# Optimization experiments

Measured on AMD Instinct MI355X. Metric: run time of the kernel, lower is better.

The kernel has to match this reference:

```python
"""Hybrid streaming-encoder trunk: DEPTH layers, each
  x += 1/2 * postnorm(SwiGLU(prenorm(x)))                       (macaron FFN #1)
  x += postnorm(W_o( sig(g_A)*P_A(GLU(S5(u))) + sig(g_B)*P_B(ChunkAttn(q,k,v)) ))
  x += 1/2 * postnorm(SwiGLU(prenorm(x)))                       (macaron FFN #2)
where u, q, k, v, g_A, g_B all come from ONE combined input projection of the
prenormed residual stream. All mixing is chunk-causal with CHUNK=64.
Input x: (BATCH, SEQ, D_MODEL) float32. Output: (BATCH, SEQ, D_MODEL).
"""
import math
import jax, jax.numpy as jnp
from jax import lax

D_MODEL = 1024
BATCH = 16
SEQ = 4096
DEPTH = 4

CHUNK = 64
SSM_WIDTH = D_MODEL // 2
SSM_GROUP = 16
SSM_GROUPS = SSM_WIDTH // SSM_GROUP
SSM_STATE = 64
DT_MIN = 1e-3
DT_MAX = 1e-1
ATT_WIDTH = D_MODEL // 2
ATT_HEAD_DIM = 64
ATT_HEADS = ATT_WIDTH // ATT_HEAD_DIM
LEFT_CHUNKS = 8
BAND = (LEFT_CHUNKS + 1) * CHUNK
MAX_REL = 128
N_REL = 2 * MAX_REL + 1
D_FF = ((8 * D_MODEL // 3 + 127) // 128) * 128
IN_WIDTH = SSM_WIDTH + 3 * ATT_WIDTH + 2 * D_MODEL
RMS_EPS = 1e-6
MASK_VALUE = -1e30


def rmsnorm(x, g):
    xf = x.astype(jnp.float32)
    y = xf * lax.rsqrt(jnp.mean(xf * xf, axis=-1, keepdims=True) + RMS_EPS)
    return (y * g.astype(jnp.float32)).astype(x.dtype)


def swiglu(h, w_gate, w_up, w_down):
    return (jax.nn.silu(h @ w_gate) * (h @ w_up)) @ w_down


def s5_scan(u, lam_re, lam_im, log_dt, b_re, b_im, c_re, c_im, d_skip):
    """u: (B,S,SSM_WIDTH). Complex diagonal SSM per group, ZOH discretised.
    lam_*: (G,P); log_dt: (G,); b_*: (G,P,H); c_*: (G,H,P); d_skip: (G,H)."""
    dtype = u.dtype
    bsz, seq, _ = u.shape
    f32 = jnp.float32
    uf = u.astype(f32).reshape(bsz, seq, SSM_GROUPS, SSM_GROUP)
    lr, li = lam_re.astype(f32), lam_im.astype(f32)
    dt = jnp.exp(log_dt.astype(f32))[:, None]
    mag = jnp.exp(lr * dt)
    ang = li * dt
    ab_re, ab_im = mag * jnp.cos(ang), mag * jnp.sin(ang)
    nr, ni = ab_re - 1.0, ab_im
    den = lr * lr + li * li
    f_re = (nr * lr + ni * li) / den
    f_im = (ni * lr - nr * li) / den
    br, bi = b_re.astype(f32), b_im.astype(f32)
    bb_re = f_re[..., None] * br - f_im[..., None] * bi
    bb_im = f_re[..., None] * bi + f_im[..., None] * br
    bu_re = jnp.einsum('bsgh,gph->bsgp', uf, bb_re)
    bu_im = jnp.einsum('bsgh,gph->bsgp', uf, bb_im)
    a_re = jnp.broadcast_to(ab_re, (1, seq, SSM_GROUPS, SSM_STATE))
    a_im = jnp.broadcast_to(ab_im, (1, seq, SSM_GROUPS, SSM_STATE))

    def combine(left, right):
        la_re, la_im, lb_re, lb_im = left
        ra_re, ra_im, rb_re, rb_im = right
        return (ra_re * la_re - ra_im * la_im,
                ra_re * la_im + ra_im * la_re,
                ra_re * lb_re - ra_im * lb_im + rb_re,
                ra_re * lb_im + ra_im * lb_re + rb_im)

    _, _, s_re, s_im = lax.associative_scan(combine, (a_re, a_im, bu_re, bu_im), axis=1)
    y = (jnp.einsum('bsgp,ghp->bsgh', s_re, c_re.astype(f32))
         - jnp.einsum('bsgp,ghp->bsgh', s_im, c_im.astype(f32))
         + d_skip.astype(f32) * uf)
    return y.reshape(bsz, seq, SSM_WIDTH).astype(dtype)


def chunk_attention(q, k, v, rel_bias):
    """q,k,v: (B,S,H,Dh); rel_bias: (H,N_REL). Each chunk attends to itself
    and the previous LEFT_CHUNKS chunks. Returns (B,S,H*Dh)."""
    bsz, seq = q.shape[0], q.shape[1]
    n_chunks = seq // CHUNK
    pad = LEFT_CHUNKS * CHUNK
    kp = jnp.pad(k, ((0, 0), (pad, 0), (0, 0), (0, 0)))
    vp = jnp.pad(v, ((0, 0), (pad, 0), (0, 0), (0, 0)))
    qc = q.reshape(bsz, n_chunks, CHUNK, ATT_HEADS, ATT_HEAD_DIM).transpose(1, 0, 2, 3, 4)
    rel = (jnp.arange(CHUNK)[:, None] + pad) - jnp.arange(BAND)[None, :]
    rel_idx = jnp.clip(rel, -MAX_REL, MAX_REL) + MAX_REL
    bias = rel_bias.astype(jnp.float32)[:, rel_idx]
    scale = ATT_HEAD_DIM ** -0.5

    def one_chunk(args):
        c, q_blk = args
        start = c * CHUNK
        k_band = lax.dynamic_slice_in_dim(kp, start, BAND, axis=1)
        v_band = lax.dynamic_slice_in_dim(vp, start, BAND, axis=1)
        s = jnp.einsum('bqhd,bkhd->bhqk', q_blk, k_band).astype(jnp.float32) * scale + bias
        valid = (start - pad + jnp.arange(BAND)) >= 0
        s = jnp.where(valid, s, MASK_VALUE)
        p = jax.nn.softmax(s, axis=-1).astype(v.dtype)
        return jnp.einsum('bhqk,bkhd->bqhd', p, v_band)

    out = lax.map(one_chunk, (jnp.arange(n_chunks), qc))
    return out.transpose(1, 0, 2, 3, 4).reshape(bsz, seq, ATT_WIDTH)


def hybrid_mixer(h, w_in, lam_re, lam_im, log_dt, b_re, b_im, c_re, c_im, d_skip,
                 w_glu_val, w_glu_gate, w_out_ssm, rel_bias, w_out_att, w_o):
    bsz, seq, _ = h.shape
    proj = h @ w_in
    o1 = SSM_WIDTH
    o2 = o1 + ATT_WIDTH
    o3 = o2 + ATT_WIDTH
    o4 = o3 + ATT_WIDTH
    o5 = o4 + D_MODEL
    u, q, k, v, g_a, g_b = jnp.split(proj, [o1, o2, o3, o4, o5], axis=-1)
    y_a = jax.nn.gelu(s5_scan(u, lam_re, lam_im, log_dt, b_re, b_im, c_re, c_im, d_skip))
    y_a = ((y_a @ w_glu_val) * jax.nn.sigmoid(y_a @ w_glu_gate)) @ w_out_ssm
    hs = (bsz, seq, ATT_HEADS, ATT_HEAD_DIM)
    y_b = chunk_attention(q.reshape(hs), k.reshape(hs), v.reshape(hs), rel_bias) @ w_out_att
    merged = jax.nn.sigmoid(g_a) * y_a + jax.nn.sigmoid(g_b) * y_b
    return merged @ w_o


def setup_inputs(seed: int = 0) -> dict:
    key = jax.random.key(seed)
    ks = jax.random.split(key, 20)
    f32 = jnp.float32
    L, G, P, H = DEPTH, SSM_GROUPS, SSM_STATE, SSM_GROUP

    def nrm(k, shape, scale):
        return jax.random.normal(k, shape, f32) * scale

    x = jax.random.normal(ks[0], (BATCH, SEQ, D_MODEL), f32)
    norm_gains = 1.0 + nrm(ks[1], (L, 6, D_MODEL), 0.05)
    ffn_w_gate = nrm(ks[2], (L, 2, D_MODEL, D_FF), D_MODEL ** -0.5)
    ffn_w_up = nrm(ks[3], (L, 2, D_MODEL, D_FF), D_MODEL ** -0.5)
    ffn_w_down = nrm(ks[4], (L, 2, D_FF, D_MODEL), D_FF ** -0.5)
    w_in = nrm(ks[5], (L, D_MODEL, IN_WIDTH), D_MODEL ** -0.5)
    lam_re = -0.5 + nrm(ks[6], (L, G, P), 0.01)
    lam_im = jnp.pi * jnp.arange(P, dtype=f32) + nrm(ks[7], (L, G, P), 0.01)
    log_dt = math.log(DT_MIN) + jax.random.uniform(ks[8], (L, G), f32) * (math.log(DT_MAX) - math.log(DT_MIN))
    b_re = nrm(ks[9], (L, G, P, H), (2 * H) ** -0.5)
    b_im = nrm(ks[10], (L, G, P, H), (2 * H) ** -0.5)
    c_re = nrm(ks[11], (L, G, H, P), P ** -0.5)
    c_im = nrm(ks[12], (L, G, H, P), P ** -0.5)
    d_skip = nrm(ks[13], (L, G, H), 1.0)
    w_glu_val = nrm(ks[14], (L, SSM_WIDTH, SSM_WIDTH), SSM_WIDTH ** -0.5)
    w_glu_gate = nrm(ks[15], (L, SSM_WIDTH, SSM_WIDTH), SSM_WIDTH ** -0.5)
    w_out_ssm = nrm(ks[16], (L, SSM_WIDTH, D_MODEL), SSM_WIDTH ** -0.5)
    rel_bias = nrm(ks[17], (L, ATT_HEADS, N_REL), 0.1)
    w_out_att = nrm(ks[18], (L, ATT_WIDTH, D_MODEL), ATT_WIDTH ** -0.5)
    w_o = nrm(ks[19], (L, D_MODEL, D_MODEL), D_MODEL ** -0.5)
    return {"x": x, "norm_gains": norm_gains, "ffn_w_gate": ffn_w_gate,
            "ffn_w_up": ffn_w_up, "ffn_w_down": ffn_w_down, "w_in": w_in,
            "lam_re": lam_re, "lam_im": lam_im, "log_dt": log_dt,
            "b_re": b_re, "b_im": b_im, "c_re": c_re, "c_im": c_im,
            "d_skip": d_skip, "w_glu_val": w_glu_val, "w_glu_gate": w_glu_gate,
            "w_out_ssm": w_out_ssm, "rel_bias": rel_bias, "w_out_att": w_out_att,
            "w_o": w_o}


def reference(x, norm_gains, ffn_w_gate, ffn_w_up, ffn_w_down, w_in,
              lam_re, lam_im, log_dt, b_re, b_im, c_re, c_im, d_skip,
              w_glu_val, w_glu_gate, w_out_ssm, rel_bias, w_out_att, w_o):
    for l in range(DEPTH):
        g = norm_gains[l]
        f1 = swiglu(rmsnorm(x, g[0]), ffn_w_gate[l, 0], ffn_w_up[l, 0], ffn_w_down[l, 0])
        x = x + 0.5 * rmsnorm(f1, g[1])
        m = hybrid_mixer(rmsnorm(x, g[2]), w_in[l], lam_re[l], lam_im[l], log_dt[l],
                         b_re[l], b_im[l], c_re[l], c_im[l], d_skip[l],
                         w_glu_val[l], w_glu_gate[l], w_out_ssm[l],
                         rel_bias[l], w_out_att[l], w_o[l])
        x = x + rmsnorm(m, g[3])
        f2 = swiglu(rmsnorm(x, g[4]), ffn_w_gate[l, 1], ffn_w_up[l, 1], ffn_w_down[l, 1])
        x = x + 0.5 * rmsnorm(f2, g[5])
    return x
```

## Files before the change

kernel.hip:

```cpp
#include <hip/hip_runtime.h>
#include <hip/hip_cooperative_groups.h>
#include <cstdio>
#include <cstdint>
namespace cg = cooperative_groups;

#define LAS __attribute__((address_space(3)))
typedef unsigned short bf16_t;
typedef short bf16x8 __attribute__((ext_vector_type(8)));
typedef short s16x4 __attribute__((ext_vector_type(4)));
typedef float f32x4 __attribute__((ext_vector_type(4)));
typedef float f32x2 __attribute__((ext_vector_type(2)));
typedef float f32x16 __attribute__((ext_vector_type(16)));
typedef unsigned u32x4 __attribute__((ext_vector_type(4)));
typedef unsigned u32x2 __attribute__((ext_vector_type(2)));
typedef __bf16 bf2_t __attribute__((ext_vector_type(2)));
#define DI __device__ __forceinline__

constexpr int NTOK = 65536, DM = 1024, FF = 2816, NL = 4, NGRP = 32, SEQ = 4096;
constexpr float RMS_EPS = 1e-6f;
constexpr int NTHREADS = 512, NWAVES = 8;
constexpr int LDS_BYTES = 131072;

constexpr size_t SZ_WGU = (size_t)5632 * 1024 * 2, SZ_WD = (size_t)1024 * 2816 * 2, SZ_WIN = (size_t)4096 * 1024 * 2;
constexpr size_t SZ_WGL = (size_t)1024 * 512 * 2, SZ_WOUT = (size_t)1024 * 1024 * 2, SZ_WO = (size_t)1024 * 1024 * 2;
constexpr size_t OFF_WGU = 0;
constexpr size_t OFF_WD = OFF_WGU + 8 * SZ_WGU;
constexpr size_t OFF_WIN = OFF_WD + 8 * SZ_WD;
constexpr size_t OFF_WGL = OFF_WIN + 4 * SZ_WIN;
constexpr size_t OFF_WOUT = OFF_WGL + 4 * SZ_WGL;
constexpr size_t OFF_WO = OFF_WOUT + 4 * SZ_WOUT;
constexpr size_t SZ_PW1 = (size_t)65 * 64 * 2 * 4;
constexpr size_t SZ_BB1 = (size_t)64 * 16 * 2 * 4;
constexpr size_t SZ_KE1 = (size_t)64 * 256 * 4;
constexpr size_t OFF_PW = OFF_WO + 4 * SZ_WO;
constexpr size_t OFF_BB = OFF_PW + 128 * SZ_PW1;
constexpr size_t OFF_KERN = OFF_BB + 128 * SZ_BB1;
constexpr size_t OFF_W1 = OFF_KERN + 128 * SZ_KE1;
constexpr size_t OFF_W2 = OFF_W1 + (size_t)32 * 256 * 1024 * 2;
constexpr size_t OFF_XN = OFF_W2 + (size_t)32 * 1024 * 1152 * 2;
constexpr size_t OFF_M1 = OFF_XN + (size_t)NTOK * 1024 * 2;
constexpr size_t OFF_SSP = OFF_M1 + (size_t)NTOK * 1024 * 2;
constexpr size_t OFF_OV = OFF_SSP + (size_t)64 * NTOK * 4;
constexpr size_t OFF_H = OFF_OV;
constexpr size_t OFF_U = OFF_OV;
constexpr size_t OFF_Q = OFF_U + (size_t)32 * 1024 * 1152 * 2;
constexpr size_t OFF_K = OFF_Q + (size_t)NTOK * 512 * 2;
constexpr size_t OFF_VT = OFF_K + (size_t)NTOK * 512 * 2;
constexpr size_t OFF_SB = OFF_VT + (size_t)NTOK * 512 * 2;
constexpr size_t OFF_S = OFF_SB + (size_t)NTOK * 1024 * 2;
constexpr size_t OV_MIX = OFF_S + (size_t)32 * 1024 * 128 * 4 - OFF_OV;
constexpr size_t OV_FFN = (size_t)NTOK * 2816 * 2;
constexpr size_t WS_END = OFF_OV + (OV_MIX > OV_FFN ? OV_MIX : OV_FFN);

DI const char* uni_ptr(const char* p) { const unsigned long long v = (unsigned long long)p; const unsigned lo = __builtin_amdgcn_readfirstlane((unsigned)v), hi = __builtin_amdgcn_readfirstlane((unsigned)(v >> 32)); return (const char*)(((unsigned long long)hi << 32) | lo); }
DI int opaque_tid(int wave_s) { int t = wave_s * 64 + (int)__builtin_amdgcn_mbcnt_hi(~0u, __builtin_amdgcn_mbcnt_lo(~0u, 0u)); asm volatile("" : "+v"(t)); return t; }
DI unsigned pk2(float a, float b) { f32x2 v = {a, b}; bf2_t r = __builtin_convertvector(v, bf2_t); return __builtin_bit_cast(unsigned, r); }
DI float bflo(unsigned u) { return __uint_as_float(u << 16); }
DI float bfhi(unsigned u) { return __uint_as_float(u & 0xffff0000u); }
DI float shx(float v, int lane, int o) { return __int_as_float(__builtin_amdgcn_ds_bpermute((lane ^ o) << 2, __float_as_int(v))); }
DI float wave_sum(float v, int lane) {
#pragma unroll
    for (int o = 1; o < 64; o <<= 1) v += shx(v, lane, o);
    return v;
}
DI float fsigmoid(float x) { return __builtin_amdgcn_rcpf(1.f + __expf(-x)); }
DI float fsilu(float x) { return x * fsigmoid(x); }
DI float fgelu_tanh(float x) { return x * fsigmoid(1.5957691216f * (x + 0.044715f * x * x * x)); }
DI u32x4 pack8(const f32x4 a, const f32x4 b) { u32x4 w; w.x = pk2(a[0], a[1]); w.y = pk2(a[2], a[3]); w.z = pk2(b[0], b[1]); w.w = pk2(b[2], b[3]); return w; }
DI void unpack8(const u32x4 w, f32x4& a, f32x4& b) { a = (f32x4){bflo(w.x), bfhi(w.x), bflo(w.y), bfhi(w.y)}; b = (f32x4){bflo(w.z), bfhi(w.z), bflo(w.w), bfhi(w.w)}; }

namespace pg8 {
constexpr int BM = 256, BK = 64, HALF = 128, HTB = HALF * BK * 2, STAGE_BYTES = 8 * HTB, NXCD = 8, WGM = 8;
DI int lds_byte(int r, int c) { const int st = (r >> 4) * 2 + (c >> 5), rr = r & 15, cc = c & 31, ob = rr * 64 + cc * 2; return st * 1024 + (ob ^ (((ob >> 9) & 1) << 5)); }
DI void stage_rc(int b, int& R, int& C) { const int st = b / 1024, sb = b % 1024, swz = sb ^ (((sb >> 9) & 1) << 5); R = (st >> 1) * 16 + swz / 64; C = (st & 1) * 32 + (swz % 64) / 2; }
DI int perm32(int rho) { const int n = rho >> 4, i = rho & 15; return 8 * (i >> 2) + 4 * n + (i & 3); }

struct Unit { int pm, pn, pb; };
struct Gemm { const char* A; const char* B; int lda, ldb; size_t a_pm, a_pb, b_pn, b_pb; int nt0, ntstep; };
struct Order {
    int nM, nN, nB, nwg, G, c, mode;
    DI void init(int nM_, int nN_, int nB_, int mode_, int G_, int c_) { nM = nM_; nN = nN_; nB = nB_; mode = mode_; nwg = nM * nN * nB; G = G_; c = c_; }
    DI bool next(int i, Unit& u) const {
        const long L = (long)i * G + c; if (L >= nwg) return false;
        if (mode == 0) {
            int wgid = (int)L; { const int q = nwg / NXCD, r = nwg % NXCD, xcd = wgid % NXCD, off = wgid / NXCD; wgid = (xcd < r ? xcd * (q + 1) : r * (q + 1) + (xcd - r) * q) + off; }
            const int nig = WGM * nN, gid = wgid / nig, fm = gid * WGM, gsz = (nM - fm) < WGM ? (nM - fm) : WGM;
            u.pm = fm + ((wgid % nig) % gsz); u.pn = (wgid % nig) / gsz; u.pb = 0;
        } else {
            const int per = nM * nN, l = (int)L; u.pb = l / per; const int rem = l % per; u.pm = rem / nN; int pn = rem % nN;
            if (mode == 2 && (i & 1)) pn = nN - 1 - pn;
            u.pn = pn;
        }
        u.pm = __builtin_amdgcn_readfirstlane(u.pm); u.pn = __builtin_amdgcn_readfirstlane(u.pn); u.pb = __builtin_amdgcn_readfirstlane(u.pb);
        return true;
    }
};

template <class Epi>
DI void gemm_phase(LAS unsigned char* lds, const Gemm g, const Order& S, const Epi& E, int wave_s) {
    const int tid = opaque_tid(wave_s);
    const int wid = __builtin_amdgcn_readfirstlane(tid >> 6), lane = tid & 63, wr = wid >> 2, wc = wid & 3, fr = lane & 15, fq = lane >> 4;
    unsigned voffA[2], voffB[2];
#pragma unroll
    for (int i = 0; i < 2; ++i) { int R, C; stage_rc(tid * 16 + i * 8192, R, C); const int Rb = (R & ~31) + perm32(R & 31);
        voffA[i] = (unsigned)(R * g.lda + C) * 2u; voffB[i] = (unsigned)(Rb * g.ldb + C) * 2u; }
    const size_t kstep = (size_t)(BK * 2);
    const size_t hstepA = (size_t)HALF * g.lda * 2, hstepB = (size_t)HALF * g.ldb * 2;
    const unsigned ldsw = (unsigned)wid * 1024u;
    const int aoff = lds_byte(wr * 64 + fr, fq * 8), boff = lds_byte(wc * 32 + fr, fq * 8);
#define PG8_SA(b, h) (((b) * 2 + (h)) * HTB)
#define PG8_SB(b, h) ((4 + (b) * 2 + (h)) * HTB)
#define PG8_STAGE(bufoff, gbase, voff) do { _Pragma("unroll") for (int _i = 0; _i < 2; ++_i) \
        __builtin_amdgcn_global_load_lds((const unsigned*)((const char*)(gbase) + (voff)[_i]), (LAS unsigned*)(lds + (bufoff) + ldsw + _i * 8192), 16, 0, 0); } while (0)
#define PG8_LDA(dst, b, h) do { _Pragma("unroll") for (int m = 0; m < 4; ++m) _Pragma("unroll") for (int k = 0; k < 2; ++k) dst[m][k] = *(const LAS bf16x8*)(lds + PG8_SA(b, h) + aoff + m * 2048 + k * 1024); } while (0)
#define PG8_LDB(dst, b, h) do { _Pragma("unroll") for (int n = 0; n < 2; ++n) _Pragma("unroll") for (int k = 0; k < 2; ++k) dst[n][k] = *(const LAS bf16x8*)(lds + PG8_SB(b, h) + boff + n * 2048 + k * 1024); } while (0)
#define PG8_MMA(ai, bj, At, Bt) do { __builtin_amdgcn_s_setprio(1); _Pragma("unroll") for (int m = 0; m < 4; ++m) _Pragma("unroll") for (int n = 0; n < 2; ++n) _Pragma("unroll") for (int k = 0; k < 2; ++k) \
        acc[ai][bj][m][n] = __builtin_amdgcn_mfma_f32_16x16x32_bf16(Bt[n][k], At[m][k], acc[ai][bj][m][n], 0, 0, 0); __builtin_amdgcn_s_setprio(0); } while (0)
#define PG8_WAIT_V(n) asm volatile("s_waitcnt vmcnt(" #n ")" ::: "memory")
#define PG8_WAIT_L(n) asm volatile("s_waitcnt lgkmcnt(" #n ")" ::: "memory")
#define PG8_BAR __builtin_amdgcn_s_barrier()
#define PG8_SCHED __builtin_amdgcn_sched_barrier(0)
    Unit cur, nxt; int ui = 0;
    if (!S.next(0, cur)) return;
    f32x4 acc[2][2][4][2];
#pragma unroll
    for (int a = 0; a < 2; ++a)
#pragma unroll
        for (int b = 0; b < 2; ++b)
#pragma unroll
            for (int m = 0; m < 4; ++m)
#pragma unroll
                for (int n = 0; n < 2; ++n) acc[a][b][m][n] = (f32x4){0.f, 0.f, 0.f, 0.f};
    bf16x8 At[4][2], B0[2][2], B1[2][2];
    const char* cA = uni_ptr(g.A + (size_t)cur.pb * g.a_pb + (size_t)cur.pm * g.a_pm);
    const char* cB = uni_ptr(g.B + (size_t)cur.pb * g.b_pb + (size_t)cur.pn * g.b_pn);
    PG8_STAGE(PG8_SB(0, 0), cB, voffB); PG8_STAGE(PG8_SB(0, 1), cB + hstepB, voffB); PG8_STAGE(PG8_SA(0, 0), cA, voffA); PG8_STAGE(PG8_SA(0, 1), cA + hstepA, voffA);
    if (wr == 1) PG8_BAR;
    PG8_WAIT_V(2); PG8_BAR;
    PG8_STAGE(PG8_SB(1, 0), cB + kstep, voffB); PG8_STAGE(PG8_SA(1, 0), cA + kstep, voffA); PG8_STAGE(PG8_SB(1, 1), cB + hstepB + kstep, voffB);
    PG8_WAIT_V(6); PG8_BAR;
    for (;;) {
        const bool has_next = S.next(ui + 1, nxt);
        const char* nA = uni_ptr(has_next ? g.A + (size_t)nxt.pb * g.a_pb + (size_t)nxt.pm * g.a_pm : cA);
        const char* nB = uni_ptr(has_next ? g.B + (size_t)nxt.pb * g.b_pb + (size_t)nxt.pn * g.b_pn : cB);
        const int nt = g.nt0 + g.ntstep * cur.pn;
        for (int t = 0; t < nt; t += 2) {
            const bool last = (t == nt - 2);
            if constexpr (Epi::HAS_MID) { if (t == Epi::TMID) E.mid(acc, cur, wr, wc, fr, fq); }
            const char* a1 = cA + (size_t)(t + 1) * kstep;
            const char* a2 = last ? nA : cA + (size_t)(t + 2) * kstep; const char* b2 = last ? nB : cB + (size_t)(t + 2) * kstep;
            const char* a3 = a2 + kstep; const char* b3 = b2 + kstep;
            PG8_LDB(B0, 0, 0); PG8_LDB(B1, 0, 1); PG8_SCHED; PG8_LDA(At, 0, 0); PG8_STAGE(PG8_SA(1, 1), a1 + hstepA, voffA);
// ... 303 lines not shown
        } else {
            const int j = (kk - 16) >> 1, h0 = ((kk - 16) & 1) * 8;
            if (j <= t) { const float* kp = gKE + (((size_t)g * 64 + (t - j)) * 16 + h) * 16 + h0;
#pragma unroll
                for (int e = 0; e < 8; ++e) v[e] = kp[e];
            } else {
#pragma unroll
                for (int e = 0; e < 8; ++e) v[e] = 0.f;
            }
        }
        u32x4 o; o.x = pk2(v[0], v[1]); o.y = pk2(v[2], v[3]); o.z = pk2(v[4], v[5]); o.w = pk2(v[6], v[7]);
        *(u32x4*)(W2 + (size_t)it * 8) = o;
    }
}

DI void ew_phase(const Params& P, const float* src, bool has_m, float coef, const float* gpost, const float* gpre, int wave_s) {
    const int tid_ = opaque_tid(wave_s), lane = tid_ & 63, wave = __builtin_amdgcn_readfirstlane(tid_ >> 6);
    unsigned char* ws = P.ws; float* xres = P.out;
    const bf16_t* M1 = (const bf16_t*)(ws + OFF_M1); const float* ssp = (const float*)(ws + OFF_SSP); bf16_t* XN = (bf16_t*)(ws + OFF_XN);
    const int gw = blockIdx.x * NWAVES + wave, NGW = gridDim.x * NWAVES;
    for (int row = gw; row < NTOK; row += NGW) {
        f32x4 v[4];
#pragma unroll
        for (int j = 0; j < 4; ++j) v[j] = *(const f32x4*)(src + (size_t)row * 1024 + j * 256 + lane * 4);
        if (has_m) {
            const float sv = ssp[(size_t)lane * NTOK + row];
            const float rstd = __builtin_amdgcn_rsqf(wave_sum(sv, lane) * (1.f / 1024.f) + RMS_EPS) * coef;
#pragma unroll
            for (int j = 0; j < 4; ++j) {
                const u32x2 w = *(const u32x2*)(M1 + (size_t)row * 1024 + j * 256 + lane * 4);
                const f32x4 gp = *(const f32x4*)(gpost + j * 256 + lane * 4);
                const f32x4 mv = {bflo(w.x), bfhi(w.x), bflo(w.y), bfhi(w.y)};
                v[j] += gp * mv * rstd;
            }
        }
#pragma unroll
        for (int j = 0; j < 4; ++j) *(f32x4*)(xres + (size_t)row * 1024 + j * 256 + lane * 4) = v[j];
        if (gpre) {
            float ss = 0.f;
#pragma unroll
            for (int j = 0; j < 4; ++j) ss += (v[j][0] * v[j][0] + v[j][1] * v[j][1]) + (v[j][2] * v[j][2] + v[j][3] * v[j][3]);
            const float rstd2 = __builtin_amdgcn_rsqf(wave_sum(ss, lane) * (1.f / 1024.f) + RMS_EPS);
#pragma unroll
            for (int j = 0; j < 4; ++j) { const f32x4 gq = *(const f32x4*)(gpre + j * 256 + lane * 4); const f32x4 o = v[j] * gq * rstd2;
                u32x2 w; w.x = pk2(o[0], o[1]); w.y = pk2(o[2], o[3]);
                *(u32x2*)(XN + (size_t)row * 1024 + j * 256 + lane * 4) = w; }
        }
    }
}

DI void carry_phase(const Params& P, int l, int wave_s) {
    const int tid_ = opaque_tid(wave_s), lane = tid_ & 63, wave = __builtin_amdgcn_readfirstlane(tid_ >> 6);
    unsigned char* ws = P.ws;
    const float* gPW = (const float*)(ws + OFF_PW) + (size_t)l * 32 * (65 * 64 * 2);
    const float* S = (const float*)(ws + OFF_S); bf16_t* U = (bf16_t*)(ws + OFF_U);
    const int gw = blockIdx.x * NWAVES + wave, NGW = gridDim.x * NWAVES;
    for (int task = gw; task < 512; task += NGW) {
        const int g = task >> 4, b = task & 15, p = lane;
        const float ar = gPW[((size_t)g * 65 + 64) * 128 + p * 2], ai = gPW[((size_t)g * 65 + 64) * 128 + p * 2 + 1];
        float xr = 0.f, xi = 0.f;
        const float* sp = S + ((size_t)g * 1024 + b * 64) * 128; bf16_t* up = U + ((size_t)g * 1024 + b * 64) * 1152;
#pragma unroll 8
        for (int c = 0; c < 64; ++c) {
            up[(size_t)c * 1152 + p] = (bf16_t)(pk2(xr, 0.f) & 0xffff); up[(size_t)c * 1152 + 64 + p] = (bf16_t)(pk2(xi, 0.f) & 0xffff);
            const float sr = sp[c * 128 + p], si = sp[c * 128 + 64 + p];
            const float nr = ar * xr - ai * xi + sr, ni = ar * xi + ai * xr + si;
            xr = nr; xi = ni;
        }
    }
}

DI int crow(int reg, int h) { return (reg & 3) + 8 * (reg >> 2) + 4 * h; }
#define MFMA32(a, b, c) __builtin_amdgcn_mfma_f32_32x32x16_bf16((a), (b), (c), 0, 0, 0)
DI bf16x8 pack_step(const f32x16& x, int s) {
    u32x4 p; p.x = pk2(x[8 * s], x[8 * s + 1]); p.y = pk2(x[8 * s + 2], x[8 * s + 3]); p.z = pk2(x[8 * s + 4], x[8 * s + 5]); p.w = pk2(x[8 * s + 6], x[8 * s + 7]);
    return __builtin_bit_cast(bf16x8, p);
}
DI void attn_phase(const Params& P, int l, LAS unsigned char* lds, int wave_s) {
    const int tid_ = opaque_tid(wave_s), lane = tid_ & 63, wave = __builtin_amdgcn_readfirstlane(tid_ >> 6);
    unsigned char* ws = P.ws;
    const bf16_t* Q = (const bf16_t*)(ws + OFF_Q); const bf16_t* K = (const bf16_t*)(ws + OFF_K); const bf16_t* VT = (const bf16_t*)(ws + OFF_VT);
    bf16_t* ZA = (bf16_t*)(ws + OFF_XN);
    LAS float* bt = (LAS float*)lds;
    const float* relb = P.in[I_RELB] + (size_t)l * 8 * 257;
    for (int i = tid_; i < 8 * 257; i += NTHREADS) bt[i] = relb[i];
    __syncthreads();
    const int n = lane & 31, gq = lane >> 5;
    for (int it = blockIdx.x; it < 2048; it += gridDim.x) {
        const int cg4 = it & 15, hd = (it >> 4) & 7, b = it >> 7;
        const int cc = cg4 * 4 + (wave >> 1), qh = wave & 1;
        const size_t tok0 = (size_t)b * SEQ + cc * 64 + qh * 32;
        bf16x8 Qf[4];
        { const bf16_t* qp = Q + (tok0 + n) * 512 + hd * 64 + gq * 8;
#pragma unroll
          for (int ks = 0; ks < 4; ++ks) Qf[ks] = *(const bf16x8*)(qp + ks * 16); }
        f32x16 O0, O1;
#pragma unroll
        for (int i = 0; i < 16; ++i) { O0[i] = 0.f; O1[i] = 0.f; }
        float mrun = -1e30f, lrun = 0.f;
        const LAS float* bth = bt + hd * 257;
        const int kt0 = cc > 8 ? cc - 8 : 0;
        for (int kt = kt0; kt <= cc; ++kt) {
            const bf16_t* kp = K + ((size_t)b * SEQ + kt * 64 + n) * 512 + hd * 64 + gq * 8;
            f32x16 s0, s1;
#pragma unroll
            for (int i = 0; i < 16; ++i) { s0[i] = 0.f; s1[i] = 0.f; }
#pragma unroll
            for (int ks = 0; ks < 4; ++ks) {
                const bf16x8 k0 = *(const bf16x8*)(kp + ks * 16), k1 = *(const bf16x8*)(kp + 32 * 512 + ks * 16);
                s0 = MFMA32(k0, Qf[ks], s0); s1 = MFMA32(k1, Qf[ks], s1);
            }
            const int delta = cc - kt;
            if (delta >= 3) { const float cb = bth[256];
#pragma unroll
                for (int i = 0; i < 16; ++i) { s0[i] += cb; s1[i] += cb; }
            } else { const int base = 64 * delta + qh * 32 + n + 128;
#pragma unroll
                for (int i = 0; i < 16; ++i) { const int key = crow(i, gq); int i0 = base - key, i1 = base - key - 32;
                    i0 = i0 > 256 ? 256 : i0; i1 = i1 > 256 ? 256 : i1; i0 = i0 < 0 ? 0 : i0; i1 = i1 < 0 ? 0 : i1;
                    s0[i] += bth[i0]; s1[i] += bth[i1]; }
            }
            float mx = s0[0];
#pragma unroll
            for (int i = 1; i < 16; ++i) mx = fmaxf(mx, s0[i]);
#pragma unroll
            for (int i = 0; i < 16; ++i) mx = fmaxf(mx, s1[i]);
            mx = fmaxf(mx, shx(mx, lane, 32));
            const float mnew = fmaxf(mrun, mx), alpha = __expf(mrun - mnew); mrun = mnew;
            float ps = 0.f;
#pragma unroll
            for (int i = 0; i < 16; ++i) { s0[i] = __expf(s0[i] - mnew); s1[i] = __expf(s1[i] - mnew); ps += s0[i] + s1[i]; }
            lrun = lrun * alpha + ps;
#pragma unroll
            for (int i = 0; i < 16; ++i) { O0[i] *= alpha; O1[i] *= alpha; }
            const bf16_t* vp = VT + (((size_t)b * 8 + hd) * 64 + n) * SEQ + kt * 64 + gq * 4;
#pragma unroll
            for (int kg = 0; kg < 2; ++kg)
#pragma unroll
                for (int s = 0; s < 2; ++s) {
                    const bf16x8 Pf = pack_step(kg == 0 ? s0 : s1, s);
                    const bf16_t* v0 = vp + 32 * kg + 16 * s;
                    const s16x4 lo0 = *(const s16x4*)(v0), hi0 = *(const s16x4*)(v0 + 8);
                    const s16x4 lo1 = *(const s16x4*)(v0 + (size_t)32 * SEQ), hi1 = *(const s16x4*)(v0 + (size_t)32 * SEQ + 8);
                    const bf16x8 V0 = __builtin_shufflevector(lo0, hi0, 0, 1, 2, 3, 4, 5, 6, 7), V1 = __builtin_shufflevector(lo1, hi1, 0, 1, 2, 3, 4, 5, 6, 7);
                    O0 = MFMA32(V0, Pf, O0); O1 = MFMA32(V1, Pf, O1);
                }
        }
        lrun += shx(lrun, lane, 32);
        const float inv = 1.f / lrun;
        bf16_t* op = ZA + (tok0 + n) * 1024 + 512 + hd * 64 + gq * 4;
#pragma unroll
        for (int g4 = 0; g4 < 4; ++g4) {
            u32x2 w0, w1;
            w0.x = pk2(O0[4 * g4] * inv, O0[4 * g4 + 1] * inv); w0.y = pk2(O0[4 * g4 + 2] * inv, O0[4 * g4 + 3] * inv);
            w1.x = pk2(O1[4 * g4] * inv, O1[4 * g4 + 1] * inv); w1.y = pk2(O1[4 * g4 + 2] * inv, O1[4 * g4 + 3] * inv);
            *(u32x2*)(op + 8 * g4) = w0; *(u32x2*)(op + 32 + 8 * g4) = w1;
        }
    }
    __syncthreads();
}

__global__ void __launch_bounds__(NTHREADS, 2) mk_fwd(Params P) {
    extern __shared__ __attribute__((aligned(16))) unsigned char lds_raw[];
    LAS unsigned char* lds = (LAS unsigned char*)lds_raw;
    cg::grid_group grid = cg::this_grid();
    const int tid = threadIdx.x, lane = tid & 63, wave = __builtin_amdgcn_readfirstlane(tid >> 6);
    const int G = gridDim.x, bx = blockIdx.x;
    unsigned char* ws = P.ws;
    const int gw = bx * NWAVES + wave, NGW = G * NWAVES;

    {
        for (int lg = bx; lg < 128; lg += G) s5_tables(P, lds, lg);
        __syncthreads();
        LAS float* scr = (LAS float*)(lds + wave * 8704);
        for (int l = 0; l < NL; ++l) {
            for (int f = 0; f < 2; ++f) {
                bf16_t* wgu = (bf16_t*)(ws + OFF_WGU + (size_t)(l * 2 + f) * SZ_WGU);
                cvt_matrix(P.in[I_WGATE] + (size_t)(l * 2 + f) * 1024 * 2816, 1024, 2816, wgu, 1024, 0, 1, scr, gw, NGW, lane);
                cvt_matrix(P.in[I_WUP] + (size_t)(l * 2 + f) * 1024 * 2816, 1024, 2816, wgu, 1024, 0, 2, scr, gw, NGW, lane);
                cvt_matrix(P.in[I_WDOWN] + (size_t)(l * 2 + f) * 2816 * 1024, 2816, 1024, (bf16_t*)(ws + OFF_WD + (size_t)(l * 2 + f) * SZ_WD), 2816, 0, 0, scr, gw, NGW, lane);
            }
            cvt_matrix(P.in[I_WIN] + (size_t)l * 1024 * 4096, 1024, 4096, (bf16_t*)(ws + OFF_WIN + (size_t)l * SZ_WIN), 1024, 0, 3, scr, gw, NGW, lane);
            bf16_t* wgl = (bf16_t*)(ws + OFF_WGL + (size_t)l * SZ_WGL);
            cvt_matrix(P.in[I_GLUV] + (size_t)l * 512 * 512, 512, 512, wgl, 512, 0, 1, scr, gw, NGW, lane);
            cvt_matrix(P.in[I_GLUG] + (size_t)l * 512 * 512, 512, 512, wgl, 512, 0, 2, scr, gw, NGW, lane);
            bf16_t* wout = (bf16_t*)(ws + OFF_WOUT + (size_t)l * SZ_WOUT);
            cvt_matrix(P.in[I_OSSM] + (size_t)l * 512 * 1024, 512, 1024, wout, 1024, 0, 0, scr, gw, NGW, lane);
            cvt_matrix(P.in[I_OATT] + (size_t)l * 512 * 1024, 512, 1024, wout, 1024, 512, 0, scr, gw, NGW, lane);
            cvt_matrix(P.in[I_WO] + (size_t)l * 1024 * 1024, 1024, 1024, (bf16_t*)(ws + OFF_WO + (size_t)l * SZ_WO), 1024, 0, 0, scr, gw, NGW, lane);
        }
        ew_phase(P, P.in[I_X], false, 0.f, nullptr, P.in[I_GAINS], wave);
        __syncthreads();
    }
    grid.sync();

    for (int step = 0; step < 12; ++step) {
        const int l = step / 3, s = step % 3;
        unsigned char* ws = P.ws; asm volatile("" : "+s"(ws));
        pg8::Gemm gfin;
        if (s != 1) {
            const int f = s >> 1;
            pg8::Gemm g{(const char*)(ws + OFF_XN), (const char*)(ws + OFF_WGU + (size_t)(l * 2 + f) * SZ_WGU), 1024, 1024, (size_t)256 * 1024 * 2, 0, (size_t)256 * 1024 * 2, 0, 16, 0};
            pg8::Order S; S.init(256, 22, 1, 0, G, bx);
            EpiGated<0> E{(bf16_t*)(ws + OFF_H), 2816};
            pg8::gemm_phase(lds, g, S, E, wave);
            grid.sync();
            gfin = pg8::Gemm{(const char*)(ws + OFF_H), (const char*)(ws + OFF_WD + (size_t)(l * 2 + f) * SZ_WD), 2816, 2816, (size_t)256 * 2816 * 2, 0, (size_t)256 * 2816 * 2, 0, 44, 0};
        } else {
            {
                pg8::Gemm g{(const char*)(ws + OFF_XN), (const char*)(ws + OFF_WIN + (size_t)l * SZ_WIN), 1024, 1024, (size_t)256 * 1024 * 2, 0, (size_t)256 * 1024 * 2, 0, 16, 0};
                pg8::Order S; S.init(256, 16, 1, 0, G, bx);
                EpiWin E{(bf16_t*)(ws + OFF_U), (bf16_t*)(ws + OFF_Q), (bf16_t*)(ws + OFF_K), (bf16_t*)(ws + OFF_VT), (bf16_t*)(ws + OFF_M1), (bf16_t*)(ws + OFF_SB)};
                pg8::gemm_phase(lds, g, S, E, wave);
            }
            grid.sync();
            {
                pg8::Gemm g{(const char*)(ws + OFF_U) + 256, (const char*)(ws + OFF_W1), 1152, 1024, (size_t)256 * 1152 * 2, (size_t)1024 * 1152 * 2, 0, (size_t)256 * 1024 * 2, 16, 0};
                pg8::Order S; S.init(4, 1, 32, 1, G, bx);
                EpiS E{(float*)(ws + OFF_S)};
                pg8::gemm_phase(lds, g, S, E, wave);
                __syncthreads();
                attn_phase(P, l, lds, wave);
            }
            grid.sync();
            carry_phase(P, l, wave);
            grid.sync();
            {
                pg8::Gemm g{(const char*)(ws + OFF_U), (const char*)(ws + OFF_W2), 1152, 1152, (size_t)256 * 1152 * 2, (size_t)1024 * 1152 * 2, (size_t)256 * 1152 * 2, (size_t)1024 * 1152 * 2, 6, 4};
                pg8::Order S; S.init(4, 4, 32, 2, G, bx);
                EpiY E{(bf16_t*)(ws + OFF_Q)};
                pg8::gemm_phase(lds, g, S, E, wave);
            }
            grid.sync();
            {
                pg8::Gemm g{(const char*)(ws + OFF_Q), (const char*)(ws + OFF_WGL + (size_t)l * SZ_WGL), 512, 512, (size_t)256 * 512 * 2, 0, (size_t)256 * 512 * 2, 0, 8, 0};
                pg8::Order S; S.init(256, 4, 1, 0, G, bx);
                EpiGated<1> E{(bf16_t*)(ws + OFF_XN), 1024};
                pg8::gemm_phase(lds, g, S, E, wave);
            }
            grid.sync();
            {
                pg8::Gemm g{(const char*)(ws + OFF_XN), (const char*)(ws + OFF_WOUT + (size_t)l * SZ_WOUT), 1024, 1024, (size_t)256 * 1024 * 2, 0, (size_t)256 * 1024 * 2, 0, 16, 0};
                pg8::Order S; S.init(256, 4, 1, 0, G, bx);
                EpiMerge E{(const bf16_t*)(ws + OFF_M1), (const bf16_t*)(ws + OFF_SB), (bf16_t*)(ws + OFF_K), wave};
                pg8::gemm_phase(lds, g, S, E, wave);
            }
            grid.sync();
            gfin = pg8::Gemm{(const char*)(ws + OFF_K), (const char*)(ws + OFF_WO + (size_t)l * SZ_WO), 1024, 1024, (size_t)256 * 1024 * 2, 0, (size_t)256 * 1024 * 2, 0, 16, 0};
        }
        {
            pg8::Order S; S.init(256, 4, 1, 0, G, bx);
            EpiDown E{(bf16_t*)(ws + OFF_M1), (float*)(ws + OFF_SSP)};
            pg8::gemm_phase(lds, gfin, S, E, wave);
        }
        grid.sync();
        {
            const float* gains = P.in[I_GAINS];
            ew_phase(P, P.out, true, s == 1 ? 1.f : 0.5f, gains + (size_t)(2 * step + 1) * 1024, step == 11 ? nullptr : gains + (size_t)(2 * step + 2) * 1024, wave);
            if (s == 0) build_w12(P, l, wave);
        }
        if (step != 11) grid.sync();
    }
}

extern "C" void kernel_launch(void* const* d_in, const int* in_sizes, int n_in, void* d_out, int out_size, void* d_ws, size_t ws_size, hipStream_t stream) {
    static int grid = 0;
    if (grid == 0) {
        if (n_in != 20 || out_size != NTOK * DM || ws_size < WS_END) { fprintf(stderr, "kernel_launch: unexpected shapes: n_in %d out %d ws %zu (need %zu)\n", n_in, out_size, ws_size, (size_t)WS_END); grid = -1; return; }
        int dev = 0, cus = 0, per_cu = 0;
        hipGetDevice(&dev);
        hipDeviceGetAttribute(&cus, hipDeviceAttributeMultiprocessorCount, dev);
        if (hipFuncSetAttribute((const void*)mk_fwd, hipFuncAttributeMaxDynamicSharedMemorySize, LDS_BYTES) != hipSuccess) { fprintf(stderr, "kernel_launch: hipFuncSetAttribute failed\n"); grid = -1; return; }
        if (hipOccupancyMaxActiveBlocksPerMultiprocessor(&per_cu, (const void*)mk_fwd, NTHREADS, LDS_BYTES) != hipSuccess || per_cu < 1) { fprintf(stderr, "kernel_launch: occupancy query failed (%d)\n", per_cu); per_cu = 1; }
        (void)hipGetLastError();
        grid = cus * per_cu;
    }
    if (grid < 0) return;
    Params p{};
    for (int i = 0; i < 20; ++i) p.in[i] = (const float*)d_in[i];
    p.out = (float*)d_out; p.ws = (unsigned char*)d_ws;
    void* args[] = {&p};
    hipError_t e = hipLaunchCooperativeKernel((const void*)mk_fwd, dim3(grid), dim3(NTHREADS), args, LDS_BYTES, stream);
    if (e != hipSuccess) fprintf(stderr, "cooperative launch failed: %s (grid %d)\n", hipGetErrorString(e), grid);
}
```

Baseline: 17.25 ms.

## Add hierarchical XCD-aware grid barrier and LDS-staged K/V in chunk attention

Replaces cooperative-groups grid.sync with a custom two-level barrier: blocks first sync per XCD through atomics, then one representative per XCD syncs globally. The barrier words live in a zeroed region at the end of the workspace. Attention now assigns each workgroup a 4-chunk query group and stages the shared K/V tiles in double-buffered LDS, so one global load is reused across the four chunks instead of every wave reloading K/V. This adds repeat-count macros for profiling (all default to single execution), an extra memset per launch, and spin/timeout barrier logic that risks hangs or ordering bugs.

```diff
diff --git a/kernel.hip b/kernel.hip
--- a/kernel.hip
+++ b/kernel.hip
@@ -19,7 +19,29 @@
 constexpr int NTOK = 65536, DM = 1024, FF = 2816, NL = 4, NGRP = 32, SEQ = 4096;
 constexpr float RMS_EPS = 1e-6f;
 constexpr int NTHREADS = 512, NWAVES = 8;
-constexpr int LDS_BYTES = 131072;
+constexpr int LDS_MAIN = 131072, LDS_BYTES = LDS_MAIN + 16;
+#ifndef REP_GEMM
+#define REP_GEMM 1
+#endif
+#ifndef REP_SYNC
+#define REP_SYNC 1
+#endif
+#ifndef REP_EW
+#define REP_EW 0
+#endif
+#ifndef REP_PRO
+#define REP_PRO 1
+#endif
+#ifndef REP_CARRY
+#define REP_CARRY 1
+#endif
+#ifndef REP_BUILD
+#define REP_BUILD 1
+#endif
+#define GSYNC() do { _Pragma("unroll 1") for (int rs_ = 0; rs_ < REP_SYNC; ++rs_) xcd_barrier(xbar, wave); } while (0)
+#ifndef REP_ATTN
+#define REP_ATTN 1
+#endif
 
 constexpr size_t SZ_WGU = (size_t)5632 * 1024 * 2, SZ_WD = (size_t)1024 * 2816 * 2, SZ_WIN = (size_t)4096 * 1024 * 2;
 constexpr size_t SZ_WGL = (size_t)1024 * 512 * 2, SZ_WOUT = (size_t)1024 * 1024 * 2, SZ_WO = (size_t)1024 * 1024 * 2;
@@ -50,7 +72,9 @@
 constexpr size_t OFF_S = OFF_SB + (size_t)NTOK * 1024 * 2;
 constexpr size_t OV_MIX = OFF_S + (size_t)32 * 1024 * 128 * 4 - OFF_OV;
 constexpr size_t OV_FFN = (size_t)NTOK * 2816 * 2;
-constexpr size_t WS_END = OFF_OV + (OV_MIX > OV_FFN ? OV_MIX : OV_FFN);
+constexpr size_t OFF_BAR = OFF_OV + (OV_MIX > OV_FFN ? OV_MIX : OV_FFN);
+constexpr size_t BAR_BYTES = 16384;
+constexpr size_t WS_END = OFF_BAR + BAR_BYTES;
 
 DI const char* uni_ptr(const char* p) { const unsigned long long v = (unsigned long long)p; const unsigned lo = __builtin_amdgcn_readfirstlane((unsigned)v), hi = __builtin_amdgcn_readfirstlane((unsigned)(v >> 32)); return (const char*)(((unsigned long long)hi << 32) | lo); }
 DI int opaque_tid(int wave_s) { int t = wave_s * 64 + (int)__builtin_amdgcn_mbcnt_hi(~0u, __builtin_amdgcn_mbcnt_lo(~0u, 0u)); asm volatile("" : "+v"(t)); return t; }
@@ -68,6 +92,63 @@
 DI float fgelu_tanh(float x) { return x * fsigmoid(1.5957691216f * (x + 0.044715f * x * x * x)); }
 DI u32x4 pack8(const f32x4 a, const f32x4 b) { u32x4 w; w.x = pk2(a[0], a[1]); w.y = pk2(a[2], a[3]); w.z = pk2(b[0], b[1]); w.w = pk2(b[2], b[3]); return w; }
 DI void unpack8(const u32x4 w, f32x4& a, f32x4& b) { a = (f32x4){bflo(w.x), bfhi(w.x), bflo(w.y), bfhi(w.y)}; b = (f32x4){bflo(w.z), bfhi(w.z), bflo(w.w), bfhi(w.w)}; }
+
+
+#define XB_TMO      128
+#define XB_XCNT(j)  (256  + 64 * (j))
+#define XB_XSUB(j)  (1280 + 64 * (j))
+#define XB_XGEN(j)  (2304 + 64 * (j))
+#define XB_TOP      3328
+#define XB_TOPGEN   3392
+#define XCD_BAR_WORDS 3456
+#define XB_SPIN_CAP (1u << 20)
+DI unsigned xb_ld(unsigned* p)              { return __hip_atomic_load(p, __ATOMIC_RELAXED, __HIP_MEMORY_SCOPE_AGENT); }
+DI unsigned xb_add(unsigned* p, unsigned v) { return __hip_atomic_fetch_add(p, v, __ATOMIC_RELAXED, __HIP_MEMORY_SCOPE_AGENT); }
+DI unsigned xb_xcc_id() { return (unsigned)__builtin_amdgcn_s_getreg((3 << 11) | 20) & 0xFu; }
+#define XB_SPIN(cond, bar) do { unsigned _sp = 0; while (cond) { __builtin_amdgcn_s_sleep(1); \
+    if ((++_sp & 255u) == 0u) { if (xb_ld(&(bar)[XB_TMO])) break; if (_sp > XB_SPIN_CAP) { atomicAdd(&(bar)[XB_TMO], 1u); break; } } } } while (0)
+struct XcdBarrier { unsigned* bar; unsigned x; volatile LAS unsigned* st; };
+DI void xcd_barrier_complete(unsigned* bar, unsigned x, unsigned& nloc, unsigned& nx) {
+    const unsigned G = gridDim.x;
+    unsigned sum, cnt, mine, sp = 0u;
+    for (;;) {
+        sum = 0u; cnt = 0u; mine = 0u;
+#pragma unroll
+        for (unsigned j = 0; j < 16; ++j) { const unsigned c = xb_ld(&bar[XB_XCNT(j)]); sum += c; cnt += (c > 0u) ? 1u : 0u; mine = (j == x) ? c : mine; }
+        if (sum == G) break;
+        __builtin_amdgcn_s_sleep(1);
+        if ((++sp & 255u) == 0u) { if (xb_ld(&bar[XB_TMO])) break; if (sp > XB_SPIN_CAP) { atomicAdd(&bar[XB_TMO], 1u); break; } }
+    }
+    nloc = mine > 0u ? mine : 1u; nx = cnt > 0u ? cnt : 1u;
+}
+DI void xcd_barrier(const XcdBarrier& b, int wave_s) {
+    asm volatile("s_waitcnt vmcnt(0)" ::: "memory");
+    __syncthreads();
+    if (opaque_tid(wave_s) == 0) {
+        unsigned* bar = b.bar;
+        __builtin_amdgcn_s_waitcnt(0);
+        unsigned nloc = b.st[0], nx = b.st[1];
+        if (nloc == 0u) { xcd_barrier_complete(bar, b.x, nloc, nx); b.st[0] = nloc; b.st[1] = nx; }
+        const unsigned old = xb_add(&bar[XB_XSUB(b.x)], 1u);
+        const unsigned gen = old / nloc;
+        if (old + 1u == (gen + 1u) * nloc) {
+            __builtin_amdgcn_fence(__ATOMIC_RELEASE, "agent");
+            asm volatile("s_waitcnt vmcnt(0)" ::: "memory");
+            const unsigned og = xb_add(&bar[XB_TOP], 1u);
+            const unsigned tg = og / nx;
+            if (og + 1u == (tg + 1u) * nx) xb_add(&bar[XB_TOPGEN], 1u);
+            else XB_SPIN(xb_ld(&bar[XB_TOPGEN]) == tg, bar);
+            __builtin_amdgcn_fence(__ATOMIC_ACQUIRE, "agent");
+            xb_add(&bar[XB_XGEN(b.x)], 1u);
+            asm volatile("s_waitcnt vmcnt(0)" ::: "memory");
+        } else {
+            XB_SPIN(xb_ld(&bar[XB_XGEN(b.x)]) == gen, bar);
+            __builtin_amdgcn_fence(__ATOMIC_ACQUIRE, "agent");
+            asm volatile("s_waitcnt vmcnt(0)" ::: "memory");
+        }
+    }
+    __syncthreads();
+}
 
 namespace pg8 {
 constexpr int BM = 256, BK = 64, HALF = 128, HTB = HALF * BK * 2, STAGE_BYTES = 8 * HTB, NXCD = 8, WGM = 8;
@@ -537,13 +618,18 @@
     const bf16_t* Q = (const bf16_t*)(ws + OFF_Q); const bf16_t* K = (const bf16_t*)(ws + OFF_K); const bf16_t* VT = (const bf16_t*)(ws + OFF_VT);
     bf16_t* ZA = (bf16_t*)(ws + OFF_XN);
     LAS float* bt = (LAS float*)lds;
+    LAS unsigned char* kbuf = lds + 8448;
+    LAS unsigned char* vbuf = kbuf + 2 * 9216;
     const float* relb = P.in[I_RELB] + (size_t)l * 8 * 257;
     for (int i = tid_; i < 8 * 257; i += NTHREADS) bt[i] = relb[i];
     __syncthreads();
     const int n = lane & 31, gq = lane >> 5;
+    const int ci = wave >> 1, qh = wave & 1;
+    const int lr = tid_ >> 3, lsg = tid_ & 7;
     for (int it = blockIdx.x; it < 2048; it += gridDim.x) {
-        const int cg4 = it & 15, hd = (it >> 4) & 7, b = it >> 7;
-        const int cc = cg4 * 4 + (wave >> 1), qh = wave & 1;
+        const int y = it >> 4, cg4 = ((it & 15) + (it >> 8)) & 15, hd = y & 7, b = y >> 3;
+        const int c0 = cg4 * 4, cc = c0 + ci;
+        const int ktlo = c0 > 8 ? c0 - 8 : 0, kthi = c0 + 3;
         const size_t tok0 = (size_t)b * SEQ + cc * 64 + qh * 32;
         bf16x8 Qf[4];
         { const bf16_t* qp = Q + (tok0 + n) * 512 + hd * 64 + gq * 8;
@@ -554,52 +640,61 @@
         for (int i = 0; i < 16; ++i) { O0[i] = 0.f; O1[i] = 0.f; }
         float mrun = -1e30f, lrun = 0.f;
         const LAS float* bth = bt + hd * 257;
-        const int kt0 = cc > 8 ? cc - 8 : 0;
-        for (int kt = kt0; kt <= cc; ++kt) {
-            const bf16_t* kp = K + ((size_t)b * SEQ + kt * 64 + n) * 512 + hd * 64 + gq * 8;
-            f32x16 s0, s1;
-#pragma unroll
-            for (int i = 0; i < 16; ++i) { s0[i] = 0.f; s1[i] = 0.f; }
-#pragma unroll
-            for (int ks = 0; ks < 4; ++ks) {
-                const bf16x8 k0 = *(const bf16x8*)(kp + ks * 16), k1 = *(const bf16x8*)(kp + 32 * 512 + ks * 16);
-                s0 = MFMA32(k0, Qf[ks], s0); s1 = MFMA32(k1, Qf[ks], s1);
-            }
-            const int delta = cc - kt;
-            if (delta >= 3) { const float cb = bth[256];
-#pragma unroll
-                for (int i = 0; i < 16; ++i) { s0[i] += cb; s1[i] += cb; }
-            } else { const int base = 64 * delta + qh * 32 + n + 128;
-#pragma unroll
-                for (int i = 0; i < 16; ++i) { const int key = crow(i, gq); int i0 = base - key, i1 = base - key - 32;
-                    i0 = i0 > 256 ? 256 : i0; i1 = i1 > 256 ? 256 : i1; i0 = i0 < 0 ? 0 : i0; i1 = i1 < 0 ? 0 : i1;
-                    s0[i] += bth[i0]; s1[i] += bth[i1]; }
-            }
-            float mx = s0[0];
-#pragma unroll
-            for (int i = 1; i < 16; ++i) mx = fmaxf(mx, s0[i]);
-#pragma unroll
-            for (int i = 0; i < 16; ++i) mx = fmaxf(mx, s1[i]);
-            mx = fmaxf(mx, shx(mx, lane, 32));
-            const float mnew = fmaxf(mrun, mx), alpha = __expf(mrun - mnew); mrun = mnew;
-            float ps = 0.f;
-#pragma unroll
-            for (int i = 0; i < 16; ++i) { s0[i] = __expf(s0[i] - mnew); s1[i] = __expf(s1[i] - mnew); ps += s0[i] + s1[i]; }
-            lrun = lrun * alpha + ps;
-#pragma unroll
-            for (int i = 0; i < 16; ++i) { O0[i] *= alpha; O1[i] *= alpha; }
-            const bf16_t* vp = VT + (((size_t)b * 8 + hd) * 64 + n) * SEQ + kt * 64 + gq * 4;
-#pragma unroll
-            for (int kg = 0; kg < 2; ++kg)
-#pragma unroll
-                for (int s = 0; s < 2; ++s) {
-                    const bf16x8 Pf = pack_step(kg == 0 ? s0 : s1, s);
-                    const bf16_t* v0 = vp + 32 * kg + 16 * s;
-                    const s16x4 lo0 = *(const s16x4*)(v0), hi0 = *(const s16x4*)(v0 + 8);
-                    const s16x4 lo1 = *(const s16x4*)(v0 + (size_t)32 * SEQ), hi1 = *(const s16x4*)(v0 + (size_t)32 * SEQ + 8);
-                    const bf16x8 V0 = __builtin_shufflevector(lo0, hi0, 0, 1, 2, 3, 4, 5, 6, 7), V1 = __builtin_shufflevector(lo1, hi1, 0, 1, 2, 3, 4, 5, 6, 7);
-                    O0 = MFMA32(V0, Pf, O0); O1 = MFMA32(V1, Pf, O1);
+        const bf16_t* kgp = K + ((size_t)b * SEQ + lr) * 512 + hd * 64 + lsg * 8;
+        const bf16_t* vgp = VT + (((size_t)b * 8 + hd) * 64 + lr) * SEQ + lsg * 8;
+        u32x4 kreg = *(const u32x4*)(kgp + (size_t)ktlo * 64 * 512), vreg = *(const u32x4*)(vgp + ktlo * 64);
+        for (int kt = ktlo; kt <= kthi; ++kt) {
+            const int buf = (kt - ktlo) & 1;
+            LAS unsigned char* kb = kbuf + buf * 9216; LAS unsigned char* vb = vbuf + buf * 8704;
+            *(LAS u32x4*)(kb + lr * 144 + lsg * 16) = kreg;
+            { u32x2 a; a.x = vreg.x; a.y = vreg.y; u32x2 c; c.x = vreg.z; c.y = vreg.w;
+              *(LAS u32x2*)(vb + lr * 136 + lsg * 16) = a; *(LAS u32x2*)(vb + lr * 136 + lsg * 16 + 8) = c; }
+            __syncthreads();
+            if (kt < kthi) { kreg = *(const u32x4*)(kgp + (size_t)(kt + 1) * 64 * 512); vreg = *(const u32x4*)(vgp + (kt + 1) * 64); }
+            if (kt + 8 >= cc && kt <= cc) {
+                f32x16 s0, s1;
+#pragma unroll
+                for (int i = 0; i < 16; ++i) { s0[i] = 0.f; s1[i] = 0.f; }
+#pragma unroll
+                for (int ks = 0; ks < 4; ++ks) {
+                    const bf16x8 k0 = *(const LAS bf16x8*)(kb + n * 144 + ks * 32 + gq * 16), k1 = *(const LAS bf16x8*)(kb + (32 + n) * 144 + ks * 32 + gq * 16);
+                    s0 = MFMA32(k0, Qf[ks], s0); s1 = MFMA32(k1, Qf[ks], s1);
                 }
+                const int delta = cc - kt;
+                if (delta >= 3) { const float cb = bth[256];
+#pragma unroll
+                    for (int i = 0; i < 16; ++i) { s0[i] += cb; s1[i] += cb; }
+                } else { const int base = 64 * delta + qh * 32 + n + 128;
+#pragma unroll
+                    for (int i = 0; i < 16; ++i) { const int key = crow(i, gq); int i0 = base - key, i1 = base - key - 32;
+                        i0 = i0 > 256 ? 256 : i0; i1 = i1 > 256 ? 256 : i1; i0 = i0 < 0 ? 0 : i0; i1 = i1 < 0 ? 0 : i1;
+                        s0[i] += bth[i0]; s1[i] += bth[i1]; }
+                }
+                float mx = s0[0];
+#pragma unroll
+                for (int i = 1; i < 16; ++i) mx = fmaxf(mx, s0[i]);
+#pragma unroll
+                for (int i = 0; i < 16; ++i) mx = fmaxf(mx, s1[i]);
+                mx = fmaxf(mx, shx(mx, lane, 32));
+                const float mnew = fmaxf(mrun, mx), alpha = __expf(mrun - mnew); mrun = mnew;
+                float ps = 0.f;
+#pragma unroll
+                for (int i = 0; i < 16; ++i) { s0[i] = __expf(s0[i] - mnew); s1[i] = __expf(s1[i] - mnew); ps += s0[i] + s1[i]; }
+                lrun = lrun * alpha + ps;
+#pragma unroll
+                for (int i = 0; i < 16; ++i) { O0[i] *= alpha; O1[i] *= alpha; }
+#pragma unroll
+                for (int kg = 0; kg < 2; ++kg)
+#pragma unroll
+                    for (int s = 0; s < 2; ++s) {
+                        const bf16x8 Pf = pack_step(kg == 0 ? s0 : s1, s);
+                        const LAS unsigned char* v0 = vb + n * 136 + 64 * kg + 32 * s + 8 * gq;
+                        const s16x4 lo0 = *(const LAS s16x4*)(v0), hi0 = *(const LAS s16x4*)(v0 + 16);
+                        const s16x4 lo1 = *(const LAS s16x4*)(v0 + 32 * 136), hi1 = *(const LAS s16x4*)(v0 + 32 * 136 + 16);
+                        const bf16x8 V0 = __builtin_shufflevector(lo0, hi0, 0, 1, 2, 3, 4, 5, 6, 7), V1 = __builtin_shufflevector(lo1, hi1, 0, 1, 2, 3, 4, 5, 6, 7);
+                        O0 = MFMA32(V0, Pf, O0); O1 = MFMA32(V1, Pf, O1);
+                    }
+            }
         }
         lrun += shx(lrun, lane, 32);
         const float inv = 1.f / lrun;
@@ -611,8 +706,8 @@
             w1.x = pk2(O1[4 * g4] * inv, O1[4 * g4 + 1] * inv); w1.y = pk2(O1[4 * g4 + 2] * inv, O1[4 * g4 + 3] * inv);
             *(u32x2*)(op + 8 * g4) = w0; *(u32x2*)(op + 32 + 8 * g4) = w1;
         }
-    }
-    __syncthreads();
+        __syncthreads();
+    }
 }
 
 __global__ void __launch_bounds__(NTHREADS, 2) mk_fwd(Params P) {
@@ -623,8 +718,14 @@
     const int G = gridDim.x, bx = blockIdx.x;
     unsigned char* ws = P.ws;
     const int gw = bx * NWAVES + wave, NGW = G * NWAVES;
+    volatile LAS unsigned* xst = (volatile LAS unsigned*)(lds + LDS_MAIN);
+    if (tid == 0) { xst[0] = 0u; xst[1] = 0u; }
+    __syncthreads();
+    XcdBarrier xbar; xbar.bar = (unsigned*)(ws + OFF_BAR); xbar.x = xb_xcc_id(); xbar.st = xst;
+    if (tid == 0) (void)xb_add(&xbar.bar[XB_XCNT(xbar.x)], 1u);
 
     {
+        _Pragma("unroll 1") for (int rp_ = 0; rp_ < REP_PRO; ++rp_) {
         for (int lg = bx; lg < 128; lg += G) s5_tables(P, lds, lg);
         __syncthreads();
         LAS float* scr = (LAS float*)(lds + wave * 8704);
@@ -644,6 +745,7 @@
             cvt_matrix(P.in[I_OATT] + (size_t)l * 512 * 1024, 512, 1024, wout, 1024, 512, 0, scr, gw, NGW, lane);
             cvt_matrix(P.in[I_WO] + (size_t)l * 1024 * 1024, 1024, 1024, (bf16_t*)(ws + OFF_WO + (size_t)l * SZ_WO), 1024, 0, 0, scr, gw, NGW, lane);
         }
+        }
         ew_phase(P, P.in[I_X], false, 0.f, nullptr, P.in[I_GAINS], wave);
         __syncthreads();
     }
@@ -658,63 +760,64 @@
             pg8::Gemm g{(const char*)(ws + OFF_XN), (const char*)(ws + OFF_WGU + (size_t)(l * 2 + f) * SZ_WGU), 1024, 1024, (size_t)256 * 1024 * 2, 0, (size_t)256 * 1024 * 2, 0, 16, 0};
             pg8::Order S; S.init(256, 22, 1, 0, G, bx);
             EpiGated<0> E{(bf16_t*)(ws + OFF_H), 2816};
-            pg8::gemm_phase(lds, g, S, E, wave);
-            grid.sync();
+            _Pragma("unroll 1") for (int rep_ = 0; rep_ < REP_GEMM; ++rep_) pg8::gemm_phase(lds, g, S, E, wave);
+            GSYNC();
             gfin = pg8::Gemm{(const char*)(ws + OFF_H), (const char*)(ws + OFF_WD + (size_t)(l * 2 + f) * SZ_WD), 2816, 2816, (size_t)256 * 2816 * 2, 0, (size_t)256 * 2816 * 2, 0, 44, 0};
         } else {
             {
                 pg8::Gemm g{(const char*)(ws + OFF_XN), (const char*)(ws + OFF_WIN + (size_t)l * SZ_WIN), 1024, 1024, (size_t)256 * 1024 * 2, 0, (size_t)256 * 1024 * 2, 0, 16, 0};
                 pg8::Order S; S.init(256, 16, 1, 0, G, bx);
                 EpiWin E{(bf16_t*)(ws + OFF_U), (bf16_t*)(ws + OFF_Q), (bf16_t*)(ws + OFF_K), (bf16_t*)(ws + OFF_VT), (bf16_t*)(ws + OFF_M1), (bf16_t*)(ws + OFF_SB)};
-                pg8::gemm_phase(lds, g, S, E, wave);
-            }
-            grid.sync();
+                _Pragma("unroll 1") for (int rep_ = 0; rep_ < REP_GEMM; ++rep_) pg8::gemm_phase(lds, g, S, E, wave);
+            }
+            GSYNC();
             {
                 pg8::Gemm g{(const char*)(ws + OFF_U) + 256, (const char*)(ws + OFF_W1), 1152, 1024, (size_t)256 * 1152 * 2, (size_t)1024 * 1152 * 2, 0, (size_t)256 * 1024 * 2, 16, 0};
                 pg8::Order S; S.init(4, 1, 32, 1, G, bx);
                 EpiS E{(float*)(ws + OFF_S)};
-                pg8::gemm_phase(lds, g, S, E, wave);
+                _Pragma("unroll 1") for (int rep_ = 0; rep_ < REP_GEMM; ++rep_) pg8::gemm_phase(lds, g, S, E, wave);
                 __syncthreads();
-                attn_phase(P, l, lds, wave);
-            }
-            grid.sync();
-            carry_phase(P, l, wave);
-            grid.sync();
+                _Pragma("unroll 1") for (int rep_ = 0; rep_ < REP_ATTN; ++rep_) attn_phase(P, l, lds, wave);
+            }
+            GSYNC();
+            _Pragma("unroll 1") for (int rc_ = 0; rc_ < REP_CARRY; ++rc_) carry_phase(P, l, wave);
+            GSYNC();
             {
                 pg8::Gemm g{(const char*)(ws + OFF_U), (const char*)(ws + OFF_W2), 1152, 1152, (size_t)256 * 1152 * 2, (size_t)1024 * 1152 * 2, (size_t)256 * 1152 * 2, (size_t)1024 * 1152 * 2, 6, 4};
                 pg8::Order S; S.init(4, 4, 32, 2, G, bx);
                 EpiY E{(bf16_t*)(ws + OFF_Q)};
-                pg8::gemm_phase(lds, g, S, E, wave);
-            }
-            grid.sync();
+                _Pragma("unroll 1") for (int rep_ = 0; rep_ < REP_GEMM; ++rep_) pg8::gemm_phase(lds, g, S, E, wave);
+            }
+            GSYNC();
             {
                 pg8::Gemm g{(const char*)(ws + OFF_Q), (const char*)(ws + OFF_WGL + (size_t)l * SZ_WGL), 512, 512, (size_t)256 * 512 * 2, 0, (size_t)256 * 512 * 2, 0, 8, 0};
                 pg8::Order S; S.init(256, 4, 1, 0, G, bx);
                 EpiGated<1> E{(bf16_t*)(ws + OFF_XN), 1024};
-                pg8::gemm_phase(lds, g, S, E, wave);
-            }
-            grid.sync();
+                _Pragma("unroll 1") for (int rep_ = 0; rep_ < REP_GEMM; ++rep_) pg8::gemm_phase(lds, g, S, E, wave);
+            }
+            GSYNC();
             {
                 pg8::Gemm g{(const char*)(ws + OFF_XN), (const char*)(ws + OFF_WOUT + (size_t)l * SZ_WOUT), 1024, 1024, (size_t)256 * 1024 * 2, 0, (size_t)256 * 1024 * 2, 0, 16, 0};
                 pg8::Order S; S.init(256, 4, 1, 0, G, bx);
                 EpiMerge E{(const bf16_t*)(ws + OFF_M1), (const bf16_t*)(ws + OFF_SB), (bf16_t*)(ws + OFF_K), wave};
-                pg8::gemm_phase(lds, g, S, E, wave);
-            }
-            grid.sync();
+                _Pragma("unroll 1") for (int rep_ = 0; rep_ < REP_GEMM; ++rep_) pg8::gemm_phase(lds, g, S, E, wave);
+            }
+            GSYNC();
             gfin = pg8::Gemm{(const char*)(ws + OFF_K), (const char*)(ws + OFF_WO + (size_t)l * SZ_WO), 1024, 1024, (size_t)256 * 1024 * 2, 0, (size_t)256 * 1024 * 2, 0, 16, 0};
         }
         {
             pg8::Order S; S.init(256, 4, 1, 0, G, bx);
             EpiDown E{(bf16_t*)(ws + OFF_M1), (float*)(ws + OFF_SSP)};
-            pg8::gemm_phase(lds, gfin, S, E, wave);
-        }
-        grid.sync();
+            _Pragma("unroll 1") for (int rep_ = 0; rep_ < REP_GEMM; ++rep_) pg8::gemm_phase(lds, gfin, S, E, wave);
+        }
+        GSYNC();
         {
             const float* gains = P.in[I_GAINS];
             ew_phase(P, P.out, true, s == 1 ? 1.f : 0.5f, gains + (size_t)(2 * step + 1) * 1024, step == 11 ? nullptr : gains + (size_t)(2 * step + 2) * 1024, wave);
-            if (s == 0) build_w12(P, l, wave);
-        }
-        if (step != 11) grid.sync();
+            _Pragma("unroll 1") for (int re_ = 0; re_ < REP_EW; ++re_) ew_phase(P, P.out, false, 0.f, nullptr, step == 11 ? nullptr : gains + (size_t)(2 * step + 2) * 1024, wave);
+            if (s == 0) { _Pragma("unroll 1") for (int rb_ = 0; rb_ < REP_BUILD; ++rb_) build_w12(P, l, wave); }
+        }
+        if (step != 11) GSYNC();
     }
 }
 
@@ -731,6 +834,7 @@
         grid = cus * per_cu;
     }
     if (grid < 0) return;
+    if (hipMemsetAsync((char*)d_ws + OFF_BAR, 0, BAR_BYTES, stream) != hipSuccess) { fprintf(stderr, "kernel_launch: memset failed\n"); return; }
     Params p{};
     for (int i = 0; i < 20; ++i) p.in[i] = (const float*)d_in[i];
     p.out = (float*)d_out; p.ws = (unsigned char*)d_ws;
```

Measured after the change: 15.18 ms. 1.14x faster.
